# Performance work log

Measured on AMD Instinct MI355X. Metric: run time of the kernel, lower is better.

## Reference

```python
import jax
import jax.numpy as jnp
from jax import lax
import numpy as np

D_MODEL = 1024
BATCH = 2
SEQ = 8192
DEPTH = 2
DEC_BATCH = 8
DEC_SEQ = 8192

GRID_W = 64
HEAD_DIM = 64
NA_HEADS = 6
NA_WIN_H = 8
NA_WIN_W = 16
NA_DIM = NA_HEADS * HEAD_DIM
SC_DIM = 256
SC_WIDTH = 3
SWA_HEADS = 6
SWA_KV_HEADS = 2
SWA_GROUP = SWA_HEADS // SWA_KV_HEADS
SWA_WINDOW = 128
SWA_BLOCK = 128
SWA_DIM = SWA_HEADS * HEAD_DIM
SWA_KV_DIM = SWA_KV_HEADS * HEAD_DIM
T5_BUCKETS = 32
T5_MAX_DIST = 128
MIX_DIM = NA_DIM + SC_DIM + SWA_DIM
IN_SPLITS = (NA_DIM, NA_DIM, NA_DIM, SC_DIM, SC_DIM, SC_DIM, SWA_DIM, SWA_KV_DIM, SWA_KV_DIM)
IN_DIM = 3 * NA_DIM + 3 * SC_DIM + SWA_DIM + 2 * SWA_KV_DIM
MEM_LEN = 256
XA_HEADS = 4
XA_HEAD_DIM = 128
XA_DIM = XA_HEADS * XA_HEAD_DIM
PEER_HEADS = 8
PEER_NKEYS = 128
PEER_EXPERTS = PEER_NKEYS * PEER_NKEYS
PEER_TOPK = 16
PEER_KEY_DIM = 256
PEER_HALF = PEER_KEY_DIM // 2
PEER_CHUNK = 128
RMS_EPS = 1e-6
NEG_INF = -1e30


def rmsnorm(x, g):
    xf = x.astype(jnp.float32)
    y = xf * lax.rsqrt(jnp.mean(xf * xf, axis=-1, keepdims=True) + RMS_EPS)
    return (y * g.astype(jnp.float32)).astype(x.dtype)


def t5_bucket(rel):
    nb = T5_BUCKETS // 2
    max_exact = nb // 2
    ret = (rel > 0).astype(np.int32) * nb
    n = np.abs(rel)
    large = max_exact + (np.log(np.maximum(n, 1) / max_exact) / np.log(T5_MAX_DIST / max_exact) * (nb - max_exact)).astype(np.int32)
    large = np.minimum(large, nb - 1)
    return (ret + np.where(n < max_exact, n, large)).astype(np.int32)


def neighborhood_attention(q, k, v, rpb):
    b, s = q.shape[0], q.shape[1]
    rows = s // GRID_W
    kh = min(NA_WIN_H, rows)
    grid = lambda t: t.reshape(b, rows, GRID_W, NA_HEADS, HEAD_DIM)
    qg, kg, vg = grid(q), grid(k), grid(v)
    col = np.arange(GRID_W)
    col_start = np.clip(col - NA_WIN_W // 2, 0, GRID_W - NA_WIN_W)
    col_idx = col_start[:, None] + np.arange(NA_WIN_W)[None, :]
    dc_idx = col_idx - col[:, None] + (NA_WIN_W - 1)
    scale = HEAD_DIM ** -0.5

    def row_block(r):
        r0 = jnp.clip(r - kh // 2, 0, rows - kh)
        rows_idx = r0 + jnp.arange(kh)
        k_r = jnp.take(kg, rows_idx, axis=1)[:, :, col_idx]
        v_r = jnp.take(vg, rows_idx, axis=1)[:, :, col_idx]
        q_r = lax.dynamic_index_in_dim(qg, r, axis=1, keepdims=False)
        logits = jnp.einsum("bchd,bicjhd->bhcij", q_r, k_r).astype(jnp.float32) * scale
        dr_idx = rows_idx - r + (NA_WIN_H - 1)
        bias = rpb[dr_idx[None, :, None], dc_idx[:, None, :]]
        logits = logits + jnp.transpose(bias, (3, 0, 1, 2)).astype(jnp.float32)
        p = jax.nn.softmax(logits.reshape(b, NA_HEADS, GRID_W, kh * NA_WIN_W), axis=-1).reshape(logits.shape)
        return jnp.einsum("bhcij,bicjhd->bchd", p.astype(v.dtype), v_r)

    out = lax.map(row_block, jnp.arange(rows))
    return jnp.transpose(out, (1, 0, 2, 3, 4)).reshape(b, s, NA_DIM)


def short_conv_mixer(gate_b, gate_c, hx, w):
    u = gate_c * hx
    half = SC_WIDTH // 2
    s = u.shape[1]
    up = jnp.pad(u, ((0, 0), (half, half), (0, 0)))
    y = up[:, 0:s] * w[0]
    for tap in range(1, SC_WIDTH):
        y = y + up[:, tap:tap + s] * w[tap]
    return gate_b * y


def window_gqa(q, k, v, bias_off, sink):
    b, s = q.shape[0], q.shape[1]
    blk = SWA_BLOCK
    nb = s // blk
    qb = q.reshape(b, nb, blk, SWA_KV_HEADS, SWA_GROUP, HEAD_DIM)
    pad = ((0, 0), (blk, blk), (0, 0), (0, 0))
    kp = jnp.pad(k, pad).reshape(b, nb + 2, blk, SWA_KV_HEADS, HEAD_DIM)
    vp = jnp.pad(v, pad).reshape(b, nb + 2, blk, SWA_KV_HEADS, HEAD_DIM)
    kband = jnp.concatenate([kp[:, :-2], kp[:, 1:-1], kp[:, 2:]], axis=2)
    vband = jnp.concatenate([vp[:, :-2], vp[:, 1:-1], vp[:, 2:]], axis=2)
    logits = jnp.einsum("bnqhgd,bnjhd->bnhgqj", qb, kband).astype(jnp.float32) * (HEAD_DIM ** -0.5)
    a = np.arange(blk)[:, None]
    j = np.arange(3 * blk)[None, :]
    off = j - blk - a
    in_win = np.abs(off) <= SWA_WINDOW
    key_pos = (np.arange(nb)[:, None] - 1) * blk + np.arange(3 * blk)[None, :]
    valid = (key_pos >= 0) & (key_pos < s)
    mask = in_win[None, :, :] & valid[:, None, :]
    bias = bias_off[np.clip(off + SWA_WINDOW, 0, 2 * SWA_WINDOW)]
    bias = jnp.transpose(bias.reshape(blk, 3 * blk, SWA_KV_HEADS, SWA_GROUP), (2, 3, 0, 1)).astype(jnp.float32)
    logits = jnp.where(mask[None, :, None, None], logits + bias[None, None], NEG_INF)
    sk = sink.astype(jnp.float32).reshape(1, 1, SWA_KV_HEADS, SWA_GROUP, 1, 1)
    m = jnp.maximum(jnp.max(logits, axis=-1, keepdims=True), sk)
    p = jnp.exp(logits - m)
    p = p / (jnp.sum(p, axis=-1, keepdims=True) + jnp.exp(sk - m))
    out = jnp.einsum("bnhgqj,bnjhd->bnqhgd", p.astype(v.dtype), vband)
    return out.reshape(b, s, SWA_DIM)


def mem_cross_attention(xn, memn, wq, wk, wv, wo):
    b, s = xn.shape[0], xn.shape[1]
    m = memn.shape[1]
    q = (xn @ wq).reshape(b, s, XA_HEADS, XA_HEAD_DIM)
    k = (memn @ wk).reshape(b, m, XA_HEADS, XA_HEAD_DIM)
    v = (memn @ wv).reshape(b, m, XA_HEADS, XA_HEAD_DIM)
    logits = jnp.einsum("bshd,bmhd->bhsm", q, k).astype(jnp.float32) * (XA_HEAD_DIM ** -0.5)
    p = jax.nn.softmax(logits, axis=-1)
    o = jnp.einsum("bhsm,bmhd->bshd", p.astype(v.dtype), v).reshape(b, s, XA_DIM)
    return o @ wo


def peer_ffn(xn, wq, subkeys, u, v):
    b, s, d = xn.shape
    xt = xn.reshape(-1, PEER_CHUNK, d)

    def chunk(xc):
        q = (xc @ wq).reshape(PEER_CHUNK, PEER_HEADS, 2, PEER_HALF)
        scores = jnp.einsum("thpe,hpne->thpn", q, subkeys)
        top_s, top_i = lax.top_k(scores, PEER_TOPK)
        cand = top_s[:, :, 0, :, None] + top_s[:, :, 1, None, :]
        cand_idx = top_i[:, :, 0, :, None] * PEER_NKEYS + top_i[:, :, 1, None, :]
        cand = cand.reshape(PEER_CHUNK, PEER_HEADS, PEER_TOPK * PEER_TOPK)
        cand_idx = cand_idx.reshape(PEER_CHUNK, PEER_HEADS, PEER_TOPK * PEER_TOPK)
        best_s, best_pos = lax.top_k(cand, PEER_TOPK)
        expert = jnp.take_along_axis(cand_idx, best_pos, axis=-1)
        gate = jax.nn.softmax(best_s.astype(jnp.float32), axis=-1)
        act = jax.nn.gelu(jnp.einsum("thkd,td->thk", u[expert], xc).astype(jnp.float32), approximate=False)
        w = (gate * act).astype(xc.dtype)
        return jnp.einsum("thk,thkd->td", w, v[expert])

    return lax.map(chunk, xt).reshape(b, s, d)


def encoder_trunk(x, mem, norm_mix_g, w_in, na_rpb, conv_w, swa_sink, t5_bias, w_out,
                  norm_xa_g, norm_mem_g, w_xq, w_xk, w_xv, w_xo,
                  norm_ffn_g, peer_wq, peer_subkeys, peer_u, peer_v, final_g):
    b, s = x.shape[0], x.shape[1]
    offsets = np.arange(-SWA_WINDOW, SWA_WINDOW + 1)
    bias_off = t5_bias[t5_bucket(offsets)]
    split_at = [int(i) for i in np.cumsum(IN_SPLITS)[:-1]]
    for l in range(DEPTH):
        h = rmsnorm(x, norm_mix_g[l])
        z = h @ w_in[l]
        na_q, na_k, na_v, sc_b, sc_c, sc_h, sw_q, sw_k, sw_v = jnp.split(z, split_at, axis=-1)
        y_na = neighborhood_attention(na_q.reshape(b, s, NA_HEADS, HEAD_DIM),
                                      na_k.reshape(b, s, NA_HEADS, HEAD_DIM),
                                      na_v.reshape(b, s, NA_HEADS, HEAD_DIM), na_rpb[l])
        y_sc = short_conv_mixer(sc_b, sc_c, sc_h, conv_w[l])
        y_sw = window_gqa(sw_q.reshape(b, s, SWA_HEADS, HEAD_DIM),
                          sw_k.reshape(b, s, SWA_KV_HEADS, HEAD_DIM),
                          sw_v.reshape(b, s, SWA_KV_HEADS, HEAD_DIM), bias_off, swa_sink[l])
        x = x + jnp.concatenate([y_na, y_sc, y_sw], axis=-1) @ w_out[l]
        x = x + mem_cross_attention(rmsnorm(x, norm_xa_g[l]), rmsnorm(mem, norm_mem_g[l]),
                                    w_xq[l], w_xk[l], w_xv[l], w_xo[l])
        x = x + peer_ffn(rmsnorm(x, norm_ffn_g[l]), peer_wq[l], peer_subkeys[l], peer_u[l], peer_v[l])
    return rmsnorm(x, final_g)


def setup_inputs(seed: int = 0) -> dict:
    key = jax.random.key(seed)
    ks = jax.random.split(key, 24)
    f32 = jnp.float32
    nrm = lambda k, shape, scale: jax.random.normal(k, shape, f32) * scale
    gain = lambda k, shape: 1.0 + 0.02 * jax.random.normal(k, shape, f32)
    return {
        "x_prompt": nrm(ks[0], (BATCH, SEQ, D_MODEL), 1.0),
        "x_sample": nrm(ks[1], (DEC_BATCH, DEC_SEQ, D_MODEL), 1.0),
        "mem_prompt": nrm(ks[2], (BATCH, MEM_LEN, D_MODEL), 1.0),
        "mem_sample": nrm(ks[3], (DEC_BATCH, MEM_LEN, D_MODEL), 1.0),
        "norm_mix_g": gain(ks[4], (DEPTH, D_MODEL)),
        "w_in": nrm(ks[5], (DEPTH, D_MODEL, IN_DIM), D_MODEL ** -0.5),
        "na_rpb": nrm(ks[6], (DEPTH, 2 * NA_WIN_H - 1, 2 * NA_WIN_W - 1, NA_HEADS), 0.1),
        "conv_w": nrm(ks[7], (DEPTH, SC_WIDTH, SC_DIM), SC_WIDTH ** -0.5),
        "swa_sink": nrm(ks[8], (DEPTH, SWA_HEADS), 0.5),
        "t5_bias": nrm(ks[9], (T5_BUCKETS, SWA_HEADS), 0.1),
        "w_out": nrm(ks[10], (DEPTH, MIX_DIM, D_MODEL), MIX_DIM ** -0.5),
# ... rest of the reference not shown
```

## Files before the change

### kernel.hip

```cpp
#include <hip/hip_runtime.h>
#include <hip/hip_cooperative_groups.h>
#include <cstdio>
#include <cstdint>
namespace cg = cooperative_groups;

#ifndef PROBE
#define PROBE 0
#endif
#ifndef ONE_LAUNCH
#define ONE_LAUNCH 1
#endif

#define DI __device__ __forceinline__
typedef unsigned short bf16_t;
typedef short bf16x8 __attribute__((ext_vector_type(8)));
typedef short s16x4 __attribute__((ext_vector_type(4)));
typedef float f32x16 __attribute__((ext_vector_type(16)));
typedef float f32x4 __attribute__((ext_vector_type(4)));
typedef float f32x2 __attribute__((ext_vector_type(2)));
typedef unsigned u32x4 __attribute__((ext_vector_type(4)));
typedef unsigned u32x2 __attribute__((ext_vector_type(2)));
typedef __bf16 bf2_t __attribute__((ext_vector_type(2)));

constexpr int T = 81920, DM = 1024, SEQ = 8192;
// ... 131 lines not shown
DI void epi_bf16_scaled(const f32x16 (&acc)[4][2], unsigned char* smem, bf16_t* C) {
  const float* rs = (const float*)(smem + SMEM_RSTD);
  const int t = tid512(), lane = t & 63, wid = t >> 6, wm = wid >> 2, wn = wid & 3, r = lane & 31, h = lane >> 5;
  bf16_t* ct = (bf16_t*)smem + (128 * wm + 4 * h) * 264 + 64 * wn + r;
  const float* rsw = rs + 128 * wm + 4 * h;
#pragma unroll
  for (int mi = 0; mi < 4; ++mi)
#pragma unroll
    for (int i = 0; i < 16; ++i) {
      const int rowc = 32 * mi + (i & 3) + 8 * (i >> 2);
      const float sc = rsw[rowc];
#pragma unroll
      for (int ni = 0; ni < 2; ++ni) ct[rowc * 264 + 32 * ni] = bf1(acc[mi][ni][i] * sc);
    }
  __syncthreads();
  const bf16_t* cs = (const bf16_t*)smem + (t >> 5) * 264 + 8 * (t & 31);
  char* cg_ = (char*)C; const unsigned vo = (unsigned)(((t >> 5) * LDC + 8 * (t & 31)) * 2);
#pragma unroll
  for (int j = 0; j < 16; ++j) *(u32x4*)(cg_ + (size_t)(16 * j) * LDC * 2 + vo) = *(const u32x4*)(cs + 16 * j * 264);
}
DI void epi_resid(const f32x16 (&acc)[4][2], unsigned char* smem, float* X, bf16_t* XB) {
  const int t = tid512(), lane = t & 63, wid = t >> 6, wm = wid >> 2, wn = wid & 3, r = lane & 31, h = lane >> 5;
  float* ct = (float*)smem + (128 * wm + 4 * h) * 132 + 64 * (wn & 1) + r;
  const float* cs = (const float*)smem + (t >> 5) * 132 + 4 * (t & 31);
  const unsigned vo = (unsigned)((t >> 5) * DM + 4 * (t & 31));
#pragma unroll 1
  for (int hf = 0; hf < 2; ++hf) {
    if (hf) __syncthreads();
    if ((wn >> 1) == hf) {
#pragma unroll
      for (int mi = 0; mi < 4; ++mi)
#pragma unroll
        for (int i = 0; i < 16; ++i) {
          const int rowc = 32 * mi + (i & 3) + 8 * (i >> 2);
#pragma unroll
          for (int ni = 0; ni < 2; ++ni) ct[rowc * 132 + 32 * ni] = acc[mi][ni][i];
        }
    }
    __syncthreads();
    char* xg = (char*)(X + 128 * hf); char* bg = (char*)(XB + 128 * hf);
#pragma unroll
    for (int j = 0; j < 16; ++j) {
      f32x4* px = (f32x4*)(xg + ((size_t)(16 * j) * DM + vo) * 4);
      const f32x4 v = *px + *(const f32x4*)(cs + 16 * j * 132);
      *px = v;
      u32x2 pk = {pk2(v.x, v.y), pk2(v.z, v.w)};
      *(u32x2*)(bg + ((size_t)(16 * j) * DM + vo) * 2) = pk;
    }
  }
}

template <int D, class F>
DI void attn_tile(const bf16_t* Ks, const bf16_t* Vt, const bf16x8 (&qf)[D / 16], f32x16 (&o)[D / 32], float& m, float& l, F fn, int r, int h, int lane) {
  f32x16 s;
#pragma unroll
  for (int i = 0; i < 16; ++i) s[i] = 0.f;
#pragma unroll
  for (int ks = 0; ks < D / 16; ++ks) { const bf16x8 a = *(const bf16x8*)(Ks + r * (D + 8) + 16 * ks + 8 * h); s = MFMA32(a, qf[ks], s); }
  float mx = -INFINITY;
#pragma unroll
  for (int i = 0; i < 16; ++i) { s[i] = fn(s[i], i); mx = fmaxf(mx, s[i]); }
  mx = fmaxf(mx, xor32(mx, lane));
  const float mn = fmaxf(m, mx);
  const float alpha = __builtin_amdgcn_exp2f(m - mn);
  m = mn;
  float sum = 0.f;
#pragma unroll
  for (int i = 0; i < 16; ++i) { s[i] = __builtin_amdgcn_exp2f(s[i] - mn); sum += s[i]; }
  l = l * alpha + sum;
#pragma unroll
  for (int dt = 0; dt < D / 32; ++dt)
#pragma unroll
    for (int i = 0; i < 16; ++i) o[dt][i] *= alpha;
  bf16x8 pf[2];
#pragma unroll
  for (int s2 = 0; s2 < 2; ++s2) {
    u32x4 pk = {pk2(s[8 * s2], s[8 * s2 + 1]), pk2(s[8 * s2 + 2], s[8 * s2 + 3]), pk2(s[8 * s2 + 4], s[8 * s2 + 5]), pk2(s[8 * s2 + 6], s[8 * s2 + 7])};
    pf[s2] = __builtin_bit_cast(bf16x8, pk);
  }
#pragma unroll
  for (int dt = 0; dt < D / 32; ++dt)
#pragma unroll
    for (int s2 = 0; s2 < 2; ++s2) {
      const bf16_t* vp = Vt + (32 * dt + r) * 40 + 16 * s2 + 4 * h;
      const s16x4 lo = *(const s16x4*)vp, hi = *(const s16x4*)(vp + 8);
      const bf16x8 a = __builtin_shufflevector(lo, hi, 0, 1, 2, 3, 4, 5, 6, 7);
      o[dt] = MFMA32(a, pf[s2], o[dt]);
    }
}
DI void vt_store(bf16_t* Vt, u32x4 v, int c8, int kk) {
#pragma unroll
  for (int e = 0; e < 8; ++e) Vt[(8 * c8 + e) * 40 + kk] = (bf16_t)((v[e >> 1] >> (16 * (e & 1))) & 0xffffu);
}
template <int ND>
DI void attn_out(const f32x16 (&o)[ND], float l, bf16_t* yp, int h, int lane) {
  const float lt = l + xor32(l, lane);
  const float inv = 1.0f / lt;
#pragma unroll
  for (int dt = 0; dt < ND; ++dt)
#pragma unroll
    for (int g = 0; g < 4; ++g) {
      u32x2 v = {pk2(o[dt][4 * g] * inv, o[dt][4 * g + 1] * inv), pk2(o[dt][4 * g + 2] * inv, o[dt][4 * g + 3] * inv)};
      *(u32x2*)(yp + 32 * dt + 8 * g + 4 * h) = v;
    }
}

constexpr int AT64_BUF = 32 * 72 + 64 * 40;
DI void swa_item(const Params& p, int l, int item, unsigned char* smem) {
  const int t = tid(), lane = t & 63, w = t >> 6, r = lane & 31, h = lane >> 5;
  const int head = item % 6, n = (item / 6) & 63, b = item / 384, hkv = head / 3;
  bf16_t* st = (bf16_t*)smem;
  float* bt = (float*)(smem + 2 * AT64_BUF * 2);
  __syncthreads();
  for (int i = t; i < 257; i += 256) bt[i] = p.t5_bias[T5TAB[i] * 6 + head] * LOG2E;
  const size_t tok0 = (size_t)b * SEQ;
  const int q0 = n * 128 + 32 * w;
  bf16x8 qf[4];
  { const bf16_t* qp = ((bf16_t*)(p.ws + OFF_Z)) + (tok0 + q0 + r) * IN_DIM + Z_SWQ + head * 64 + 8 * h;
#pragma unroll
    for (int ks = 0; ks < 4; ++ks) qf[ks] = *(const bf16x8*)(qp + 16 * ks); }
  f32x16 o[2];
#pragma unroll
  for (int dt = 0; dt < 2; ++dt)
#pragma unroll
    for (int i = 0; i < 16; ++i) o[dt][i] = 0.f;
  float m = p.swa_sink[l * 6 + head] * LOG2E, lsum = (h == 0) ? 1.f : 0.f;
  const int kt_lo = (n == 0) ? 4 : 0, kt_hi = (n == 63) ? 8 : 12;
  const int kk = t >> 3, c8 = t & 7;
  const bf16_t* kbase = ((bf16_t*)(p.ws + OFF_Z)) + (tok0 + (size_t)(n * 128 + kk)) * IN_DIM + Z_SWK + hkv * 64 + 8 * c8;
  u32x4 kr = {0, 0, 0, 0}, vr = {0, 0, 0, 0};
  if (kt_lo == 0) { const bf16_t* kp = kbase + (ptrdiff_t)(-128) * IN_DIM; kr = *(const u32x4*)kp; vr = *(const u32x4*)(kp + 128);
    *(u32x4*)(st + kk * 72 + 8 * c8) = kr; vt_store(st + 32 * 72, vr, c8, kk); }
  __syncthreads();
  const float sc2 = 0.125f * LOG2E;
  for (int kt = 0; kt < 12; ++kt) {
    const int cur = kt & 1;
    const bool nxt = (kt + 1 >= kt_lo) && (kt + 1 < kt_hi);
    if (nxt) { const bf16_t* kp = kbase + (ptrdiff_t)(32 * (kt + 1) - 128) * IN_DIM; kr = *(const u32x4*)kp; vr = *(const u32x4*)(kp + 128); }
    if (kt >= kt_lo && kt < kt_hi && kt >= w && kt <= w + 8) {
      const int kb = 32 * kt - 128 - 32 * w - r + 4 * h;
      attn_tile<64>(st + cur * AT64_BUF, st + cur * AT64_BUF + 32 * 72, qf, o, m, lsum,
        [&](float sv, int i) { const int oi = kb + (i & 3) + 8 * (i >> 2) + 128; const bool ok = (unsigned)oi <= 256u; const float bias = bt[ok ? oi : 0]; return ok ? sv * sc2 + bias : -INFINITY; }, r, h, lane);
    }
    if (nxt) { bf16_t* sb = st + (cur ^ 1) * AT64_BUF; *(u32x4*)(sb + kk * 72 + 8 * c8) = kr; vt_store(sb + 32 * 72, vr, c8, kk); }
    __syncthreads();
  }
  attn_out<2>(o, lsum, ((bf16_t*)(p.ws + OFF_YMIX)) + (tok0 + q0 + r) * DM + 640 + head * 64, h, lane);
}

DI void na_item(const Params& p, int l, int item, unsigned char* smem) {
  const int t = tid(), lane = t & 63, w = t >> 6, r = lane & 31, h = lane >> 5;
  const int hp = item % 3, rr = (item / 3) & 127, b = item / 384;
  const int hh = w >> 1, qh = w & 1, head = 2 * hp + hh;
  bf16_t* st = (bf16_t*)smem;
  constexpr int NBUF = 2 * AT64_BUF;
  float* bt = (float*)(smem + 2 * NBUF * 2);
  __syncthreads();
  for (int i = t; i < 930; i += 256) { const int e = i % 465, hsel = i / 465; bt[i] = p.na_rpb[((size_t)l * 465 + e) * 6 + 2 * hp + hsel] * LOG2E; }
  const size_t tok0 = (size_t)b * SEQ;
  const int r0 = min(max(rr - 4, 0), 120);
  const int c = 32 * qh + r;
  bf16x8 qf[4];
  { const bf16_t* qp = ((bf16_t*)(p.ws + OFF_Z)) + (tok0 + rr * 64 + c) * IN_DIM + Z_NAQ + head * 64 + 8 * h;
#pragma unroll
    for (int ks = 0; ks < 4; ++ks) qf[ks] = *(const bf16x8*)(qp + 16 * ks); }
  f32x16 o[2];
#pragma unroll
  for (int dt = 0; dt < 2; ++dt)
#pragma unroll
    for (int i = 0; i < 16; ++i) o[dt][i] = 0.f;
  float m = -1e30f, lsum = 0.f;
  const int kk = t >> 3, c8 = t & 7;
  const bf16_t* kbase = ((bf16_t*)(p.ws + OFF_Z)) + (tok0 + (size_t)((r0 + (kk >> 4)) * 64 + (kk & 15))) * IN_DIM + Z_NAK + (2 * hp) * 64 + 8 * c8;
  u32x4 k0r, k1r, v0r, v1r;
#define NA_LDG(kt) { const bf16_t* kp = kbase + (size_t)(((kt) >> 2) * 128 + ((kt) & 3) * 16) * IN_DIM; \
// ... 108 lines not shown
}
DI void convert_job(const float* __restrict__ src, bf16_t* __restrict__ dst, size_t n4) {
  for (size_t i = (size_t)VB * 256 + tid(); i < n4; i += (size_t)NVB * 256) {
    const f32x4 v = ((const f32x4*)src)[i];
    u32x2 o = {pk2(v.x, v.y), pk2(v.z, v.w)};
    ((u32x2*)dst)[i] = o;
  }
}

constexpr float F8_SCALE = 64.0f, F8_INV = 1.0f / 64.0f;
DI unsigned pk4_fp8(f32x4 v) {
  int w = 0;
  w = __builtin_amdgcn_cvt_pk_fp8_f32(v.x * F8_SCALE, v.y * F8_SCALE, w, false);
  w = __builtin_amdgcn_cvt_pk_fp8_f32(v.z * F8_SCALE, v.w * F8_SCALE, w, true);
  return (unsigned)w;
}
DI void convert_fp8_job(const float* __restrict__ src, unsigned char* __restrict__ dst, size_t n16) {
  for (size_t i = (size_t)VB * 256 + tid(); i < n16; i += (size_t)NVB * 256) {
    const f32x4* s = (const f32x4*)src + 4 * i;
    u32x4 o = {pk4_fp8(s[0]), pk4_fp8(s[1]), pk4_fp8(s[2]), pk4_fp8(s[3])};
    ((u32x4*)dst)[i] = o;
  }
}

DI void phase_prologue(const Params& p, unsigned char* smem) {
  { const size_t n4p = (size_t)16384 * 256, n4 = (size_t)T * 256;
    for (size_t i = (size_t)VB * 256 + tid(); i < n4; i += (size_t)NVB * 256)
    { const f32x4 v = (i < n4p) ? ((const f32x4*)p.x_prompt)[i] : ((const f32x4*)p.x_sample)[i - n4p];
      ((f32x4*)p.x)[i] = v; u32x2 pk = {pk2(v.x, v.y), pk2(v.z, v.w)}; ((u32x2*)(p.ws + OFF_XB))[i] = pk; } }
  convert_job(p.mem_prompt, (bf16_t*)(p.ws + OFF_MEMB), (size_t)512 * 1024 / 4);
  convert_job(p.mem_sample, (bf16_t*)(p.ws + OFF_MEMB) + (size_t)512 * 1024, (size_t)2048 * 1024 / 4);
  for (int l = 0; l < 2; ++l) {
    transpose_job(p.w_in + (size_t)l * 1024 * 2560, 1024, 2560, p.norm_mix_g + l * 1024, ((bf16_t*)(p.ws + OFF_WIN)) + (size_t)l * 2560 * 1024, smem);
    transpose_job(p.w_out + (size_t)l * 1024 * 1024, 1024, 1024, nullptr, ((bf16_t*)(p.ws + OFF_WOUT)) + (size_t)l * 1024 * 1024, smem);
    transpose_job(p.w_xq + (size_t)l * 1024 * 512, 1024, 512, p.norm_xa_g + l * 1024, ((bf16_t*)(p.ws + OFF_WXQ)) + (size_t)l * 512 * 1024, smem);
    transpose_job(p.w_xk + (size_t)l * 1024 * 512, 1024, 512, p.norm_mem_g + l * 1024, ((bf16_t*)(p.ws + OFF_WXKV)) + (size_t)l * 1024 * 1024, smem);
    transpose_job(p.w_xv + (size_t)l * 1024 * 512, 1024, 512, p.norm_mem_g + l * 1024, ((bf16_t*)(p.ws + OFF_WXKV)) + (size_t)l * 1024 * 1024 + (size_t)512 * 1024, smem);
    transpose_job(p.w_xo + (size_t)l * 512 * 1024, 512, 1024, nullptr, ((bf16_t*)(p.ws + OFF_WXO)) + (size_t)l * 1024 * 512, smem);
    transpose_job(p.peer_wq + (size_t)l * 1024 * 2048, 1024, 2048, p.norm_ffn_g + l * 1024, ((bf16_t*)(p.ws + OFF_WPQ)) + (size_t)l * 2048 * 1024, smem);
  }
  convert_job(p.peer_subkeys, ((bf16_t*)(p.ws + OFF_SUBK)), (size_t)2 * 8 * 2 * 128 * 128 / 4);
  convert_fp8_job(p.peer_u, (unsigned char*)(p.ws + OFF_PU), (size_t)2 * 16384 * 1024 / 16);
  convert_fp8_job(p.peer_v, (unsigned char*)(p.ws + OFF_PV), (size_t)2 * 16384 * 1024 / 16);
}

#define TILE_WALK(NT, MT8) const int nx_ = gridDim.x >> 3, xcd_ = blockIdx.x & 7; \
  for (int j_ = blockIdx.x >> 3; j_ < (MT8) * (NT); j_ += nx_) { const int mt = (j_ / (NT)) * 8 + xcd_, nt = j_ % (NT);

DI void phase_in_gemm(const Params& p, int l, unsigned char* smem) {
  f32x16 acc[4][2];
  { TILE_WALK(10, 40)
    gemm_tile<true>(((bf16_t*)(p.ws + OFF_XB)) + (size_t)mt * 256 * DM, DM, ((bf16_t*)(p.ws + OFF_WIN)) + ((size_t)l * 2560 + nt * 256) * 1024, 1024, smem, acc);
    epi_bf16_scaled<IN_DIM>(acc, smem, ((bf16_t*)(p.ws + OFF_Z)) + (size_t)mt * 256 * IN_DIM + nt * 256);
  } }
  if (l == 0) {
    for (int j = blockIdx.x; j < 10 * 4 * 2; j += gridDim.x) {
      const int ll = j / 40, mt = (j % 40) >> 2, nt = j & 3;
      gemm_tile<true>(((bf16_t*)(p.ws + OFF_MEMB)) + (size_t)mt * 256 * DM, DM, ((bf16_t*)(p.ws + OFF_WXKV)) + ((size_t)ll * 1024 + nt * 256) * 1024, 1024, smem, acc);
      epi_bf16_scaled<1024>(acc, smem, ((bf16_t*)(p.ws + OFF_MEMKV)) + ((size_t)ll * 2560 + mt * 256) * 1024 + nt * 256);
    }
  }
}
DI void phase_out_gemm(const Params& p, int l, unsigned char* smem) {
  f32x16 acc[4][2];
  TILE_WALK(4, 40)
    gemm_tile<false>(((bf16_t*)(p.ws + OFF_YMIX)) + (size_t)mt * 256 * DM, DM, ((bf16_t*)(p.ws + OFF_WOUT)) + ((size_t)l * 1024 + nt * 256) * 1024, 1024, smem, acc);
    epi_resid(acc, smem, p.x + (size_t)mt * 256 * DM + nt * 256, ((bf16_t*)(p.ws + OFF_XB)) + (size_t)mt * 256 * DM + nt * 256);
  }
}
DI void phase_xq_gemm(const Params& p, int l, unsigned char* smem) {
  f32x16 acc[4][2];
  TILE_WALK(2, 40)
    gemm_tile<true>(((bf16_t*)(p.ws + OFF_XB)) + (size_t)mt * 256 * DM, DM, ((bf16_t*)(p.ws + OFF_WXQ)) + ((size_t)l * 512 + nt * 256) * 1024, 1024, smem, acc);
    epi_bf16_scaled<512>(acc, smem, ((bf16_t*)(p.ws + OFF_Q)) + (size_t)mt * 256 * 512 + nt * 256);
  }
}
DI void phase_xo_gemm(const Params& p, int l, unsigned char* smem) {
  f32x16 acc[4][2];
  TILE_WALK(4, 40)
    gemm_tile<false>(((bf16_t*)(p.ws + OFF_O)) + (size_t)mt * 256 * 512, 512, ((bf16_t*)(p.ws + OFF_WXO)) + ((size_t)l * 1024 + nt * 256) * 512, 512, smem, acc);
    epi_resid(acc, smem, p.x + (size_t)mt * 256 * DM + nt * 256, ((bf16_t*)(p.ws + OFF_XB)) + (size_t)mt * 256 * DM + nt * 256);
  }
}
DI void phase_peer_q(const Params& p, int l, unsigned char* smem) {
  f32x16 acc[4][2];
  const float* rs = (const float*)(smem + SMEM_RSTD);
  bf16_t* Qs = (bf16_t*)smem;
  TILE_WALK(8, 40)
    gemm_tile<true>(((bf16_t*)(p.ws + OFF_XB)) + (size_t)mt * 256 * DM, DM, ((bf16_t*)(p.ws + OFF_WPQ)) + ((size_t)l * 2048 + nt * 256) * 1024, 1024, smem, acc);
    const int t = tid512(), lane = t & 63, wid = t >> 6, wm = wid >> 2, wn = wid & 3, r = lane & 31, h = lane >> 5;
    {
      bf16_t* qw = Qs + (128 * wm + 4 * h) * 264 + 64 * wn + r;
      const float* rsw = rs + 128 * wm + 4 * h;
#pragma unroll
      for (int mi = 0; mi < 4; ++mi)
#pragma unroll
        for (int i = 0; i < 16; ++i) {
          const int rowc = 32 * mi + (i & 3) + 8 * (i >> 2);
          const float sc = rsw[rowc];
#pragma unroll
          for (int ni = 0; ni < 2; ++ni) qw[rowc * 264 + 32 * ni] = bf1(acc[mi][ni][i] * sc);
        }
    }
    __syncthreads();
#pragma unroll 1
    for (int pp = 0; pp < 2; ++pp) {
      const bf16_t* sk = ((bf16_t*)(p.ws + OFF_SUBK)) + ((size_t)(l * 16 + nt * 2 + pp) * 128) * 128 + r * 128 + 8 * h;
      f32x16 sc[4];
#pragma unroll
      for (int n4 = 0; n4 < 4; ++n4)
#pragma unroll
        for (int i = 0; i < 16; ++i) sc[n4][i] = 0.f;
#pragma unroll 2
      for (int ks = 0; ks < 8; ++ks) {
        const bf16x8 bq = *(const bf16x8*)(Qs + (32 * wid + r) * 264 + 128 * pp + 16 * ks + 8 * h);
#pragma unroll
        for (int n4 = 0; n4 < 4; ++n4) { const bf16x8 a = *(const bf16x8*)(sk + (32 * n4) * 128 + 16 * ks); sc[n4] = MFMA32(a, bq, sc[n4]); }
      }
#pragma unroll
      for (int n4 = 0; n4 < 4; ++n4)
#pragma unroll
        for (int i = 0; i < 16; ++i) sc[n4][i] = __uint_as_float((__float_as_uint(sc[n4][i]) & ~127u) | (unsigned)(32 * n4 + crow(i, h)));
      float res[16];
#pragma unroll
      for (int rd = 0; rd < 16; ++rd) {
        float mx = -INFINITY;
#pragma unroll
        for (int n4 = 0; n4 < 4; ++n4)
#pragma unroll
          for (int i = 0; i < 16; ++i) mx = fmaxf(mx, sc[n4][i]);
        const float M = fmaxf(mx, xor32(mx, lane));
        res[rd] = M;
#pragma unroll
        for (int n4 = 0; n4 < 4; ++n4)
#pragma unroll
          for (int i = 0; i < 16; ++i) sc[n4][i] = (sc[n4][i] == M) ? -INFINITY : sc[n4][i];
      }
      if (h == 0) {
        float* dst = ((float*)(p.ws + OFF_TOPS)) + (((size_t)mt * 256 + 32 * wid + r) * 16 + nt * 2 + pp) * 16;
#pragma unroll
        for (int g = 0; g < 4; ++g) { f32x4 v = {res[4 * g], res[4 * g + 1], res[4 * g + 2], res[4 * g + 3]}; *(f32x4*)(dst + 4 * g) = v; }
      }
    }
  }
}

DI void fp8x16_dot(const u32x4 u, const float (&xn)[16], float& d) {
#pragma unroll
  for (int dw = 0; dw < 4; ++dw) {
    const f32x2 lo = __builtin_amdgcn_cvt_pk_f32_fp8((int)u[dw], false), hi = __builtin_amdgcn_cvt_pk_f32_fp8((int)u[dw], true);
    d += lo.x * xn[4 * dw] + lo.y * xn[4 * dw + 1]; d += hi.x * xn[4 * dw + 2] + hi.y * xn[4 * dw + 3];
  }
}
DI void fp8x16_axpy(const u32x4 u, float w, float (&out)[16]) {
#pragma unroll
  for (int dw = 0; dw < 4; ++dw) {
    const f32x2 lo = __builtin_amdgcn_cvt_pk_f32_fp8((int)u[dw], false), hi = __builtin_amdgcn_cvt_pk_f32_fp8((int)u[dw], true);
    out[4 * dw] += w * lo.x; out[4 * dw + 1] += w * lo.y; out[4 * dw + 2] += w * hi.x; out[4 * dw + 3] += w * hi.y;
  }
}
DI void phase_peer_experts(const Params& p, int l, bool last) {
  const int t = tid(), lane = t & 63, wid = t >> 6;
  const unsigned char* pu = (const unsigned char*)(p.ws + OFF_PU) + (size_t)l * 16384 * 1024 + 16 * lane;
  const unsigned char* pv = (const unsigned char*)(p.ws + OFF_PV) + (size_t)l * 16384 * 1024 + 16 * lane;
  const float* gf = p.norm_ffn_g + l * 1024 + 16 * lane;
  const int pr = PAIRTAB[lane], ci = pr >> 4, cj = pr & 15;
  for (int tok = VB * 4 + wid; tok < T; tok += NVB * 4) {
    float* xr = p.x + (size_t)tok * DM + 16 * lane;
    float xn[16], out[16];
    {
      f32x4 xa[4];
#pragma unroll
      for (int k = 0; k < 4; ++k) xa[k] = *(const f32x4*)(xr + 4 * k);
      float ss = 0.f;
#pragma unroll
      for (int k = 0; k < 4; ++k) ss += xa[k].x * xa[k].x + xa[k].y * xa[k].y + xa[k].z * xa[k].z + xa[k].w * xa[k].w;
      ss = wave_sum(ss, lane);
      const float rstd = rsqrtf(ss * (1.0f / 1024.0f) + RMS_EPS);
#pragma unroll
      for (int k = 0; k < 4; ++k) { const f32x4 g = *(const f32x4*)(gf + 4 * k);
        xn[4 * k] = xa[k].x * rstd * g.x; xn[4 * k + 1] = xa[k].y * rstd * g.y; xn[4 * k + 2] = xa[k].z * rstd * g.z; xn[4 * k + 3] = xa[k].w * rstd * g.w; }
    }
#pragma unroll
    for (int k = 0; k < 16; ++k) out[k] = 0.f;
    const float* ts = ((float*)(p.ws + OFF_TOPS)) + (size_t)tok * 256;
    for (int hd = 0; hd < 8; ++hd) {
      const float sa = ts[hd * 32 + ci], sb = ts[hd * 32 + 16 + cj];
      const float val = (lane < 50) ? sa + sb : -INFINITY;
      const int idx = (int)((__float_as_uint(sa) & 127u) * 128u + (__float_as_uint(sb) & 127u));
      int rank = 0;
#pragma unroll
      for (int c = 0; c < 50; ++c) { const float vc = rdlane_f(val, c); rank += ((vc > val) || (vc == val && c < lane)) ? 1 : 0; }
      const bool selected = (rank < 16) && (lane < 50);
      unsigned long long sel = __ballot(selected);
      const float vmax = rdlane_f(val, 0);
      const float e = selected ? __expf(val - vmax) : 0.f;
      const float esum = wave_sum(e, lane);
      const float gate = e / esum;
      int ce = 0; float cgt = 0.f;
#pragma unroll
      for (int rd = 0; rd < 16; ++rd) {
        const int s = __ffsll((long long)sel) - 1; sel &= sel - 1;
        const int ex = __builtin_amdgcn_readlane(idx, s); const float gg = rdlane_f(gate, s);
        ce = (lane == rd) ? ex : ce; cgt = (lane == rd) ? gg : cgt;
      }
      float myd = 0.f;
      {
        u32x4 u[16];
#pragma unroll
        for (int k = 0; k < 16; ++k) { const int ex = __builtin_amdgcn_readlane(ce, k); u[k] = *(const u32x4*)(pu + (size_t)ex * 1024); }
#pragma unroll
        for (int k = 0; k < 16; ++k) {
          float d = 0.f;
          fp8x16_dot(u[k], xn, d);
          d = wave_sum(d, lane);
          myd = (lane == k) ? d : myd;
        }
      }
      myd *= F8_INV;
      const float wgt = cgt * (0.5f * myd * (1.0f + erff(myd * 0.70710678118654752f))) * F8_INV;
// ... 85 lines not shown
```

Baseline: 11.65 ms.

## Replace iterative PEER top-16 with bitonic sorting network; swizzle Vt LDS layout

The PEER sub-key top-16 selection replaces 16 rounds of a 64-wide max scan plus a cross-lane reduction and masking with a fixed bitonic network. It sorts four 16-element groups, merges them into a per-lane top-16, and does one cross-lane exchange and merge. This cuts the ALU work and the repeated cross-lane shuffles in the top-k step, at the cost of higher register pressure from 64 live floats. Separately, the transposed V tile in LDS gets an XOR swizzle on its column index, in both the store and the MFMA load, to reduce bank conflicts in the attention kernels.

After: 11.24 ms. -3.5%, faster.

```diff
diff --git a/kernel.hip b/kernel.hip
--- a/kernel.hip
+++ b/kernel.hip
@@ -237,15 +237,16 @@
   for (int dt = 0; dt < D / 32; ++dt)
 #pragma unroll
     for (int s2 = 0; s2 < 2; ++s2) {
-      const bf16_t* vp = Vt + (32 * dt + r) * 40 + 16 * s2 + 4 * h;
-      const s16x4 lo = *(const s16x4*)vp, hi = *(const s16x4*)(vp + 8);
+      const int cx = (4 * dt + (r >> 3)) & 7;
+      const bf16_t* vrow = Vt + (32 * dt + r) * 40;
+      const s16x4 lo = *(const s16x4*)(vrow + (((4 * s2 + h) ^ cx) << 2)), hi = *(const s16x4*)(vrow + (((4 * s2 + h + 2) ^ cx) << 2));
       const bf16x8 a = __builtin_shufflevector(lo, hi, 0, 1, 2, 3, 4, 5, 6, 7);
       o[dt] = MFMA32(a, pf[s2], o[dt]);
     }
 }
 DI void vt_store(bf16_t* Vt, u32x4 v, int c8, int kk) {
 #pragma unroll
-  for (int e = 0; e < 8; ++e) Vt[(8 * c8 + e) * 40 + kk] = (bf16_t)((v[e >> 1] >> (16 * (e & 1))) & 0xffffu);
+  for (int e = 0; e < 8; ++e) Vt[(8 * c8 + e) * 40 + (kk ^ ((c8 & 7) << 2))] = (bf16_t)((v[e >> 1] >> (16 * (e & 1))) & 0xffffu);
 }
 template <int ND>
 DI void attn_out(const f32x16 (&o)[ND], float l, bf16_t* yp, int h, int lane) {
@@ -520,6 +521,81 @@
     epi_resid(acc, smem, p.x + (size_t)mt * 256 * DM + nt * 256, ((bf16_t*)(p.ws + OFF_XB)) + (size_t)mt * 256 * DM + nt * 256);
   }
 }
+DI void topk16_pair(float (&v)[64], float (&res)[16], int lane) {
+#define CE(i, l) { const float a_ = v[i], b_ = v[l]; v[i] = fmaxf(a_, b_); v[l] = fminf(a_, b_); }
+  CE(0, 1) CE(3, 2) CE(4, 5) CE(7, 6) CE(8, 9) CE(11, 10) CE(12, 13) CE(15, 14) CE(0, 2) CE(1, 3) CE(6, 4) CE(7, 5) CE(8, 10) CE(9, 11) CE(14, 12) CE(15, 13) CE(0, 1) CE(2, 3)
+  CE(5, 4) CE(7, 6) CE(8, 9) CE(10, 11) CE(13, 12) CE(15, 14) CE(0, 4) CE(1, 5) CE(2, 6) CE(3, 7) CE(12, 8) CE(13, 9) CE(14, 10) CE(15, 11) CE(0, 2) CE(1, 3) CE(4, 6) CE(5, 7)
+  CE(10, 8) CE(11, 9) CE(14, 12) CE(15, 13) CE(0, 1) CE(2, 3) CE(4, 5) CE(6, 7) CE(9, 8) CE(11, 10) CE(13, 12) CE(15, 14) CE(0, 8) CE(1, 9) CE(2, 10) CE(3, 11) CE(4, 12) CE(5, 13)
+  CE(6, 14) CE(7, 15) CE(0, 4) CE(1, 5) CE(2, 6) CE(3, 7) CE(8, 12) CE(9, 13) CE(10, 14) CE(11, 15) CE(0, 2) CE(1, 3) CE(4, 6) CE(5, 7) CE(8, 10) CE(9, 11) CE(12, 14) CE(13, 15)
+  CE(0, 1) CE(2, 3) CE(4, 5) CE(6, 7) CE(8, 9) CE(10, 11) CE(12, 13) CE(14, 15) CE(16, 17) CE(19, 18) CE(20, 21) CE(23, 22) CE(24, 25) CE(27, 26) CE(28, 29) CE(31, 30) CE(16, 18)
+  CE(17, 19) CE(22, 20) CE(23, 21) CE(24, 26) CE(25, 27) CE(30, 28) CE(31, 29) CE(16, 17) CE(18, 19) CE(21, 20) CE(23, 22) CE(24, 25) CE(26, 27) CE(29, 28) CE(31, 30) CE(16, 20)
+  CE(17, 21) CE(18, 22) CE(19, 23) CE(28, 24) CE(29, 25) CE(30, 26) CE(31, 27) CE(16, 18) CE(17, 19) CE(20, 22) CE(21, 23) CE(26, 24) CE(27, 25) CE(30, 28) CE(31, 29) CE(16, 17)
+  CE(18, 19) CE(20, 21) CE(22, 23) CE(25, 24) CE(27, 26) CE(29, 28) CE(31, 30) CE(16, 24) CE(17, 25) CE(18, 26) CE(19, 27) CE(20, 28) CE(21, 29) CE(22, 30) CE(23, 31) CE(16, 20)
+  CE(17, 21) CE(18, 22) CE(19, 23) CE(24, 28) CE(25, 29) CE(26, 30) CE(27, 31) CE(16, 18) CE(17, 19) CE(20, 22) CE(21, 23) CE(24, 26) CE(25, 27) CE(28, 30) CE(29, 31) CE(16, 17)
+  CE(18, 19) CE(20, 21) CE(22, 23) CE(24, 25) CE(26, 27) CE(28, 29) CE(30, 31) CE(32, 33) CE(35, 34) CE(36, 37) CE(39, 38) CE(40, 41) CE(43, 42) CE(44, 45) CE(47, 46) CE(32, 34)
+  CE(33, 35) CE(38, 36) CE(39, 37) CE(40, 42) CE(41, 43) CE(46, 44) CE(47, 45) CE(32, 33) CE(34, 35) CE(37, 36) CE(39, 38) CE(40, 41) CE(42, 43) CE(45, 44) CE(47, 46) CE(32, 36)
+  CE(33, 37) CE(34, 38) CE(35, 39) CE(44, 40) CE(45, 41) CE(46, 42) CE(47, 43) CE(32, 34) CE(33, 35) CE(36, 38) CE(37, 39) CE(42, 40) CE(43, 41) CE(46, 44) CE(47, 45) CE(32, 33)
+  CE(34, 35) CE(36, 37) CE(38, 39) CE(41, 40) CE(43, 42) CE(45, 44) CE(47, 46) CE(32, 40) CE(33, 41) CE(34, 42) CE(35, 43) CE(36, 44) CE(37, 45) CE(38, 46) CE(39, 47) CE(32, 36)
+  CE(33, 37) CE(34, 38) CE(35, 39) CE(40, 44) CE(41, 45) CE(42, 46) CE(43, 47) CE(32, 34) CE(33, 35) CE(36, 38) CE(37, 39) CE(40, 42) CE(41, 43) CE(44, 46) CE(45, 47) CE(32, 33)
+  CE(34, 35) CE(36, 37) CE(38, 39) CE(40, 41) CE(42, 43) CE(44, 45) CE(46, 47) CE(48, 49) CE(51, 50) CE(52, 53) CE(55, 54) CE(56, 57) CE(59, 58) CE(60, 61) CE(63, 62) CE(48, 50)
+  CE(49, 51) CE(54, 52) CE(55, 53) CE(56, 58) CE(57, 59) CE(62, 60) CE(63, 61) CE(48, 49) CE(50, 51) CE(53, 52) CE(55, 54) CE(56, 57) CE(58, 59) CE(61, 60) CE(63, 62) CE(48, 52)
+  CE(49, 53) CE(50, 54) CE(51, 55) CE(60, 56) CE(61, 57) CE(62, 58) CE(63, 59) CE(48, 50) CE(49, 51) CE(52, 54) CE(53, 55) CE(58, 56) CE(59, 57) CE(62, 60) CE(63, 61) CE(48, 49)
+  CE(50, 51) CE(52, 53) CE(54, 55) CE(57, 56) CE(59, 58) CE(61, 60) CE(63, 62) CE(48, 56) CE(49, 57) CE(50, 58) CE(51, 59) CE(52, 60) CE(53, 61) CE(54, 62) CE(55, 63) CE(48, 52)
+  CE(49, 53) CE(50, 54) CE(51, 55) CE(56, 60) CE(57, 61) CE(58, 62) CE(59, 63) CE(48, 50) CE(49, 51) CE(52, 54) CE(53, 55) CE(56, 58) CE(57, 59) CE(60, 62) CE(61, 63) CE(48, 49)
+  CE(50, 51) CE(52, 53) CE(54, 55) CE(56, 57) CE(58, 59) CE(60, 61) CE(62, 63) v[0] = fmaxf(v[0], v[31]); v[1] = fmaxf(v[1], v[30]); v[2] = fmaxf(v[2], v[29]);
+  v[3] = fmaxf(v[3], v[28]); v[4] = fmaxf(v[4], v[27]); v[5] = fmaxf(v[5], v[26]); v[6] = fmaxf(v[6], v[25]); v[7] = fmaxf(v[7], v[24]); v[8] = fmaxf(v[8], v[23]);
+  v[9] = fmaxf(v[9], v[22]); v[10] = fmaxf(v[10], v[21]); v[11] = fmaxf(v[11], v[20]); v[12] = fmaxf(v[12], v[19]); v[13] = fmaxf(v[13], v[18]); v[14] = fmaxf(v[14], v[17]);
+  v[15] = fmaxf(v[15], v[16]); CE(0, 8) CE(1, 9) CE(2, 10) CE(3, 11) CE(4, 12) CE(5, 13) CE(6, 14) CE(7, 15) CE(0, 4) CE(1, 5) CE(2, 6) CE(3, 7) CE(8, 12) CE(9, 13) CE(10, 14)
+  CE(11, 15) CE(0, 2) CE(1, 3) CE(4, 6) CE(5, 7) CE(8, 10) CE(9, 11) CE(12, 14) CE(13, 15) CE(0, 1) CE(2, 3) CE(4, 5) CE(6, 7) CE(8, 9) CE(10, 11) CE(12, 13) CE(14, 15)
+  v[32] = fmaxf(v[32], v[63]); v[33] = fmaxf(v[33], v[62]); v[34] = fmaxf(v[34], v[61]); v[35] = fmaxf(v[35], v[60]); v[36] = fmaxf(v[36], v[59]); v[37] = fmaxf(v[37], v[58]);
+  v[38] = fmaxf(v[38], v[57]); v[39] = fmaxf(v[39], v[56]); v[40] = fmaxf(v[40], v[55]); v[41] = fmaxf(v[41], v[54]); v[42] = fmaxf(v[42], v[53]); v[43] = fmaxf(v[43], v[52]);
+  v[44] = fmaxf(v[44], v[51]); v[45] = fmaxf(v[45], v[50]); v[46] = fmaxf(v[46], v[49]); v[47] = fmaxf(v[47], v[48]); CE(32, 40) CE(33, 41) CE(34, 42) CE(35, 43) CE(36, 44)
+  CE(37, 45) CE(38, 46) CE(39, 47) CE(32, 36) CE(33, 37) CE(34, 38) CE(35, 39) CE(40, 44) CE(41, 45) CE(42, 46) CE(43, 47) CE(32, 34) CE(33, 35) CE(36, 38) CE(37, 39) CE(40, 42)
+  CE(41, 43) CE(44, 46) CE(45, 47) CE(32, 33) CE(34, 35) CE(36, 37) CE(38, 39) CE(40, 41) CE(42, 43) CE(44, 45) CE(46, 47) v[0] = fmaxf(v[0], v[47]); v[1] = fmaxf(v[1], v[46]);
+  v[2] = fmaxf(v[2], v[45]); v[3] = fmaxf(v[3], v[44]); v[4] = fmaxf(v[4], v[43]); v[5] = fmaxf(v[5], v[42]); v[6] = fmaxf(v[6], v[41]); v[7] = fmaxf(v[7], v[40]);
+  v[8] = fmaxf(v[8], v[39]); v[9] = fmaxf(v[9], v[38]); v[10] = fmaxf(v[10], v[37]); v[11] = fmaxf(v[11], v[36]); v[12] = fmaxf(v[12], v[35]); v[13] = fmaxf(v[13], v[34]);
+  v[14] = fmaxf(v[14], v[33]); v[15] = fmaxf(v[15], v[32]); CE(0, 8) CE(1, 9) CE(2, 10) CE(3, 11) CE(4, 12) CE(5, 13) CE(6, 14) CE(7, 15) CE(0, 4) CE(1, 5) CE(2, 6) CE(3, 7)
+  CE(8, 12) CE(9, 13) CE(10, 14) CE(11, 15) CE(0, 2) CE(1, 3) CE(4, 6) CE(5, 7) CE(8, 10) CE(9, 11) CE(12, 14) CE(13, 15) CE(0, 1) CE(2, 3) CE(4, 5) CE(6, 7) CE(8, 9) CE(10, 11)
+  CE(12, 13) CE(14, 15)
+  float pq[16];
+#pragma unroll
+  for (int i = 0; i < 16; ++i) pq[i] = xor32(v[i], lane);
+#pragma unroll
+  for (int i = 0; i < 16; ++i) res[i] = fmaxf(v[i], pq[15 - i]);
+  { const float a_ = res[0], b_ = res[8]; res[0] = fmaxf(a_, b_); res[8] = fminf(a_, b_); }
+  { const float a_ = res[1], b_ = res[9]; res[1] = fmaxf(a_, b_); res[9] = fminf(a_, b_); }
+  { const float a_ = res[2], b_ = res[10]; res[2] = fmaxf(a_, b_); res[10] = fminf(a_, b_); }
+  { const float a_ = res[3], b_ = res[11]; res[3] = fmaxf(a_, b_); res[11] = fminf(a_, b_); }
+  { const float a_ = res[4], b_ = res[12]; res[4] = fmaxf(a_, b_); res[12] = fminf(a_, b_); }
+  { const float a_ = res[5], b_ = res[13]; res[5] = fmaxf(a_, b_); res[13] = fminf(a_, b_); }
+  { const float a_ = res[6], b_ = res[14]; res[6] = fmaxf(a_, b_); res[14] = fminf(a_, b_); }
+  { const float a_ = res[7], b_ = res[15]; res[7] = fmaxf(a_, b_); res[15] = fminf(a_, b_); }
+  { const float a_ = res[0], b_ = res[4]; res[0] = fmaxf(a_, b_); res[4] = fminf(a_, b_); }
+  { const float a_ = res[1], b_ = res[5]; res[1] = fmaxf(a_, b_); res[5] = fminf(a_, b_); }
+  { const float a_ = res[2], b_ = res[6]; res[2] = fmaxf(a_, b_); res[6] = fminf(a_, b_); }
+  { const float a_ = res[3], b_ = res[7]; res[3] = fmaxf(a_, b_); res[7] = fminf(a_, b_); }
+  { const float a_ = res[8], b_ = res[12]; res[8] = fmaxf(a_, b_); res[12] = fminf(a_, b_); }
+  { const float a_ = res[9], b_ = res[13]; res[9] = fmaxf(a_, b_); res[13] = fminf(a_, b_); }
+  { const float a_ = res[10], b_ = res[14]; res[10] = fmaxf(a_, b_); res[14] = fminf(a_, b_); }
+  { const float a_ = res[11], b_ = res[15]; res[11] = fmaxf(a_, b_); res[15] = fminf(a_, b_); }
+  { const float a_ = res[0], b_ = res[2]; res[0] = fmaxf(a_, b_); res[2] = fminf(a_, b_); }
+  { const float a_ = res[1], b_ = res[3]; res[1] = fmaxf(a_, b_); res[3] = fminf(a_, b_); }
+  { const float a_ = res[4], b_ = res[6]; res[4] = fmaxf(a_, b_); res[6] = fminf(a_, b_); }
+  { const float a_ = res[5], b_ = res[7]; res[5] = fmaxf(a_, b_); res[7] = fminf(a_, b_); }
+  { const float a_ = res[8], b_ = res[10]; res[8] = fmaxf(a_, b_); res[10] = fminf(a_, b_); }
+  { const float a_ = res[9], b_ = res[11]; res[9] = fmaxf(a_, b_); res[11] = fminf(a_, b_); }
+  { const float a_ = res[12], b_ = res[14]; res[12] = fmaxf(a_, b_); res[14] = fminf(a_, b_); }
+  { const float a_ = res[13], b_ = res[15]; res[13] = fmaxf(a_, b_); res[15] = fminf(a_, b_); }
+  { const float a_ = res[0], b_ = res[1]; res[0] = fmaxf(a_, b_); res[1] = fminf(a_, b_); }
+  { const float a_ = res[2], b_ = res[3]; res[2] = fmaxf(a_, b_); res[3] = fminf(a_, b_); }
+  { const float a_ = res[4], b_ = res[5]; res[4] = fmaxf(a_, b_); res[5] = fminf(a_, b_); }
+  { const float a_ = res[6], b_ = res[7]; res[6] = fmaxf(a_, b_); res[7] = fminf(a_, b_); }
+  { const float a_ = res[8], b_ = res[9]; res[8] = fmaxf(a_, b_); res[9] = fminf(a_, b_); }
+  { const float a_ = res[10], b_ = res[11]; res[10] = fmaxf(a_, b_); res[11] = fminf(a_, b_); }
+  { const float a_ = res[12], b_ = res[13]; res[12] = fmaxf(a_, b_); res[13] = fminf(a_, b_); }
+  { const float a_ = res[14], b_ = res[15]; res[14] = fmaxf(a_, b_); res[15] = fminf(a_, b_); }
+#undef CE
+}
 DI void phase_peer_q(const Params& p, int l, unsigned char* smem) {
   f32x16 acc[4][2];
   const float* rs = (const float*)(smem + SMEM_RSTD);
@@ -555,25 +631,12 @@
 #pragma unroll
         for (int n4 = 0; n4 < 4; ++n4) { const bf16x8 a = *(const bf16x8*)(sk + (32 * n4) * 128 + 16 * ks); sc[n4] = MFMA32(a, bq, sc[n4]); }
       }
+      float v[64], res[16];
 #pragma unroll
       for (int n4 = 0; n4 < 4; ++n4)
 #pragma unroll
-        for (int i = 0; i < 16; ++i) sc[n4][i] = __uint_as_float((__float_as_uint(sc[n4][i]) & ~127u) | (unsigned)(32 * n4 + crow(i, h)));
-      float res[16];
-#pragma unroll
-      for (int rd = 0; rd < 16; ++rd) {
-        float mx = -INFINITY;
-#pragma unroll
-        for (int n4 = 0; n4 < 4; ++n4)
-#pragma unroll
-          for (int i = 0; i < 16; ++i) mx = fmaxf(mx, sc[n4][i]);
-        const float M = fmaxf(mx, xor32(mx, lane));
-        res[rd] = M;
-#pragma unroll
-        for (int n4 = 0; n4 < 4; ++n4)
-#pragma unroll
-          for (int i = 0; i < 16; ++i) sc[n4][i] = (sc[n4][i] == M) ? -INFINITY : sc[n4][i];
-      }
+        for (int i = 0; i < 16; ++i) v[16 * n4 + i] = __uint_as_float((__float_as_uint(sc[n4][i]) & ~127u) | (unsigned)(32 * n4 + crow(i, h)));
+      topk16_pair(v, res, lane);
       if (h == 0) {
         float* dst = ((float*)(p.ws + OFF_TOPS)) + (((size_t)mt * 256 + 32 * wid + r) * 16 + nt * 2 + pp) * 16;
 #pragma unroll
```
